# Performance work log

Measured on AMD Instinct MI355X. Metric: run time of the kernel, lower is better.

The kernel has to match this reference:

```python
"""One inference step of a hybrid autoregressive decoder trunk (DEPTH layers), prompt and sample groups sharing weights.

Layer (pre-RMSNorm, plain residual adds):
  1. parallel head groups: ONE combined input projection w_in -> [pooling-mixer channels | GLA q | GLA k | GLA v | GLA output gate | GLA forget-gate low-rank];
     mixer A = multi-scale causal pooling (4 channel groups, trailing windows 2/4/8/16, mean minus token, per-group linear map, per-channel scale);
     mixer B = gated linear attention (4 heads, dk=64, dv=128, low-rank per-key forget gate, chunked exact per-token causal recurrence, per-head RMSNorm, swish output gate);
     outputs concatenated -> ONE output projection w_out.
  2. cross-attention (4 heads) into 256 memory tokens.
  3. squared-ReLU MLP (hidden 4*D_MODEL).
Final RMSNorm after the last layer.

Inputs: x_prompt (BATCH, SEQ, D_MODEL); x_sample (DEC_BATCH, DEC_SEQ, D_MODEL);
  state_pool (DEPTH, DEC_BATCH, POOL_BUF, POOL_WIDTH): last 15 pooling-mixer input rows;
  state_gla (DEPTH, DEC_BATCH, GLA_HEADS, GLA_DK, GLA_DV): GLA recurrent state;
  cache_mem_k, cache_mem_v (DEPTH, DEC_BATCH, MEM_TOKENS, MEM_HEADS, MEM_HEAD_DIM): memory keys / values;
  mem_prompt (BATCH, MEM_TOKENS, D_MODEL); then per-layer weights with a leading DEPTH axis.
Returns (y_prompt (BATCH, SEQ, D_MODEL), y_sample (DEC_BATCH, DEC_SEQ, D_MODEL),
  state_pool_prompt (DEPTH, BATCH, POOL_BUF, POOL_WIDTH), state_gla_prompt (DEPTH, BATCH, GLA_HEADS, GLA_DK, GLA_DV),
  cache_mem_k_prompt (DEPTH, BATCH, MEM_TOKENS, MEM_HEADS, MEM_HEAD_DIM), cache_mem_v_prompt (same),
  state_pool_sample (DEPTH, DEC_BATCH, POOL_BUF, POOL_WIDTH), state_gla_sample (DEPTH, DEC_BATCH, GLA_HEADS, GLA_DK, GLA_DV)).
"""
import jax
import jax.numpy as jnp
from jax import lax

D_MODEL = 1024
BATCH = 8
SEQ = 2048
DEPTH = 1
DEC_BATCH = 128
DEC_SEQ = 1

MIX_WIDTH = D_MODEL
POOL_WIDTH = MIX_WIDTH // 2
POOL_WINDOWS = (2, 4, 8, 16)
POOL_GROUPS = len(POOL_WINDOWS)
POOL_GROUP_WIDTH = POOL_WIDTH // POOL_GROUPS
POOL_BUF = max(POOL_WINDOWS) - 1
GLA_WIDTH = MIX_WIDTH - POOL_WIDTH
GLA_HEADS = 4
GLA_DV = GLA_WIDTH // GLA_HEADS
GLA_DK = GLA_DV // 2
GLA_KEY_WIDTH = GLA_HEADS * GLA_DK
GLA_GATE_RANK = 16
GLA_GATE_NORM = 16.0
GLA_CHUNK = 64
MEM_TOKENS = 256
MEM_HEADS = 4
MEM_HEAD_DIM = D_MODEL // MEM_HEADS
D_FF = 4 * D_MODEL
EPS = 1e-6
SPLITS = (POOL_WIDTH, POOL_WIDTH + GLA_KEY_WIDTH, POOL_WIDTH + 2 * GLA_KEY_WIDTH,
          POOL_WIDTH + 2 * GLA_KEY_WIDTH + GLA_WIDTH, POOL_WIDTH + 2 * GLA_KEY_WIDTH + 2 * GLA_WIDTH)
IN_COLS = POOL_WIDTH + 2 * GLA_KEY_WIDTH + 2 * GLA_WIDTH + GLA_GATE_RANK


def _rmsnorm(x, g):
    xf = x.astype(jnp.float32)
    r = xf * lax.rsqrt(jnp.mean(xf * xf, axis=-1, keepdims=True) + EPS)
    return (r * g.astype(jnp.float32)).astype(x.dtype)


def _pool_mixer(u_ext, n_prefix, w_pool, pool_scale):
    b, length, _ = u_ext.shape
    uf = u_ext.astype(jnp.float32)
    cs = jnp.concatenate([jnp.zeros((b, 1, POOL_WIDTH), jnp.float32), jnp.cumsum(uf, axis=1)], axis=1)
    idx = jnp.arange(n_prefix, length)
    u_new = uf[:, n_prefix:]
    outs = []
    for gi, w in enumerate(POOL_WINDOWS):
        c0 = gi * POOL_GROUP_WIDTH
        c1 = c0 + POOL_GROUP_WIDTH
        lo = jnp.maximum(idx + 1 - w, 0)
        win_sum = cs[:, idx + 1, c0:c1] - cs[:, lo, c0:c1]
        count = (idx + 1 - lo).astype(jnp.float32)[None, :, None]
        pooled = win_sum / count - u_new[:, :, c0:c1]
        outs.append(jnp.einsum('btc,cd->btd', pooled, w_pool[gi].astype(jnp.float32)))
    y = jnp.concatenate(outs, axis=-1) * pool_scale.astype(jnp.float32)
    return y.astype(u_ext.dtype)


def _to_chunks(a, n_chunks, chunk):
    b, t, h, d = a.shape
    pad = n_chunks * chunk - t
    a = jnp.pad(a.astype(jnp.float32), ((0, 0), (0, pad), (0, 0), (0, 0)))
    a = a.reshape(b, n_chunks, chunk, h, d)
    return jnp.transpose(a, (1, 0, 3, 2, 4))


def _gla(q, k, v, log_f, s0):
    b, t = q.shape[:2]
    chunk = min(GLA_CHUNK, t)
    n_chunks = -(-t // chunk)
    qc, kc, vc, gc = (_to_chunks(a, n_chunks, chunk) for a in (q, k, v, log_f))
    cum = jnp.cumsum(gc, axis=3)
    cum_last = cum[:, :, :, -1:, :]
    q_dec = qc * jnp.exp(cum)
    k_inv = kc * jnp.exp(-cum)
    k_end = kc * jnp.exp(cum_last - cum)
    causal = jnp.tril(jnp.ones((chunk, chunk), jnp.float32))
    scores = jnp.einsum('nbhid,nbhjd->nbhij', q_dec, k_inv) * causal
    o_intra = jnp.einsum('nbhij,nbhjv->nbhiv', scores, vc)

    def step(state, inp):
        q_c, k_c, v_c, last_c = inp
        o_c = jnp.einsum('bhid,bhdv->bhiv', q_c, state)
        state = jnp.exp(last_c[:, :, 0, :])[..., None] * state + jnp.einsum('bhjd,bhjv->bhdv', k_c, v_c)
        return state, o_c

    s_fin, o_inter = lax.scan(step, s0.astype(jnp.float32), (q_dec, k_end, vc, cum_last))
    o = jnp.transpose(o_intra + o_inter, (1, 0, 3, 2, 4)).reshape(b, n_chunks * chunk, GLA_HEADS, GLA_DV)
    return o[:, :t], s_fin


def _mem_kv(mem, mem_norm_g, w_km, w_vm):
    b = mem.shape[0]
    mn = _rmsnorm(mem, mem_norm_g)
    mk = jnp.einsum('bmd,dc->bmc', mn, w_km).reshape(b, MEM_TOKENS, MEM_HEADS, MEM_HEAD_DIM)
    mv = jnp.einsum('bmd,dc->bmc', mn, w_vm).reshape(b, MEM_TOKENS, MEM_HEADS, MEM_HEAD_DIM)
    return mk, mv


def _layer(x, pool_prefix, gla_state, mem_k, mem_v, norm_mix_g, w_in, w_forget_up, b_forget, w_pool,
           pool_scale, gla_norm_g, w_out, norm_mem_g, w_qm, w_om, norm_ffn_g, w_up, w_down):
    b, t, _ = x.shape
    h = _rmsnorm(x, norm_mix_g)
    proj = jnp.einsum('btd,dc->btc', h, w_in)
    u, q, k, v, gate, f_low = jnp.split(proj, SPLITS, axis=-1)
    u_ext = jnp.concatenate([pool_prefix.astype(u.dtype), u], axis=1)
    pool_out = _pool_mixer(u_ext, pool_prefix.shape[1], w_pool, pool_scale)
    new_pool = u_ext[:, -POOL_BUF:]
    log_f = jax.nn.log_sigmoid((jnp.einsum('btr,rk->btk', f_low, w_forget_up) + b_forget).astype(jnp.float32)) / GLA_GATE_NORM
    q = q.reshape(b, t, GLA_HEADS, GLA_DK) * (GLA_DK ** -0.5)
    k = k.reshape(b, t, GLA_HEADS, GLA_DK)
    v = v.reshape(b, t, GLA_HEADS, GLA_DV)
    log_f = log_f.reshape(b, t, GLA_HEADS, GLA_DK)
    o, new_gla = _gla(q, k, v, log_f, gla_state)
    o = _rmsnorm(o, gla_norm_g).reshape(b, t, GLA_WIDTH).astype(x.dtype) * jax.nn.silu(gate)
    mixed = jnp.concatenate([pool_out, o], axis=-1)
    x = x + jnp.einsum('btc,cd->btd', mixed, w_out)
    hm = _rmsnorm(x, norm_mem_g)
    qm = jnp.einsum('btd,dc->btc', hm, w_qm).reshape(b, t, MEM_HEADS, MEM_HEAD_DIM)
    s = jnp.einsum('bthd,bmhd->bhtm', qm.astype(jnp.float32), mem_k.astype(jnp.float32)) * (MEM_HEAD_DIM ** -0.5)
    p = jax.nn.softmax(s, axis=-1)
    ctx = jnp.einsum('bhtm,bmhd->bthd', p, mem_v.astype(jnp.float32)).reshape(b, t, D_MODEL).astype(x.dtype)
    x = x + jnp.einsum('btc,cd->btd', ctx, w_om)
    hf = _rmsnorm(x, norm_ffn_g)
    a = jax.nn.relu(jnp.einsum('btd,df->btf', hf, w_up))
    x = x + jnp.einsum('btf,fd->btd', a * a, w_down)
    return x, new_pool, new_gla.astype(gla_state.dtype)


def setup_inputs(seed: int = 0) -> dict:
    key = jax.random.key(seed)
    ks = jax.random.split(key, 32)
    f32 = jnp.float32

    def nrm(k, shape, scale):
        return jax.random.normal(k, shape, f32) * scale

    def gain(k, shape):
        return 1.0 + 0.02 * jax.random.normal(k, shape, f32)

    L = DEPTH
    return {
        'x_prompt': nrm(ks[0], (BATCH, SEQ, D_MODEL), 1.0),
        'x_sample': nrm(ks[1], (DEC_BATCH, DEC_SEQ, D_MODEL), 1.0),
        'state_pool': nrm(ks[2], (L, DEC_BATCH, POOL_BUF, POOL_WIDTH), 1.0),
        'state_gla': nrm(ks[3], (L, DEC_BATCH, GLA_HEADS, GLA_DK, GLA_DV), 0.5),
        'cache_mem_k': nrm(ks[4], (L, DEC_BATCH, MEM_TOKENS, MEM_HEADS, MEM_HEAD_DIM), 1.0),
        'cache_mem_v': nrm(ks[5], (L, DEC_BATCH, MEM_TOKENS, MEM_HEADS, MEM_HEAD_DIM), 1.0),
        'mem_prompt': nrm(ks[6], (BATCH, MEM_TOKENS, D_MODEL), 1.0),
        'norm_mix_g': gain(ks[7], (L, D_MODEL)),
        'w_in': nrm(ks[8], (L, D_MODEL, IN_COLS), D_MODEL ** -0.5),
        'w_forget_up': nrm(ks[9], (L, GLA_GATE_RANK, GLA_KEY_WIDTH), GLA_GATE_RANK ** -0.5),
        'b_forget': nrm(ks[10], (L, GLA_KEY_WIDTH), 0.1),
        'w_pool': nrm(ks[11], (L, POOL_GROUPS, POOL_GROUP_WIDTH, POOL_GROUP_WIDTH), POOL_GROUP_WIDTH ** -0.5),
        'pool_scale': gain(ks[12], (L, POOL_WIDTH)),
        'gla_norm_g': gain(ks[13], (L, GLA_HEADS, GLA_DV)),
        'w_out': nrm(ks[14], (L, MIX_WIDTH, D_MODEL), MIX_WIDTH ** -0.5),
        'mem_norm_g': gain(ks[15], (L, D_MODEL)),
        'w_km': nrm(ks[16], (L, D_MODEL, D_MODEL), D_MODEL ** -0.5),
        'w_vm': nrm(ks[17], (L, D_MODEL, D_MODEL), D_MODEL ** -0.5),
        'norm_mem_g': gain(ks[18], (L, D_MODEL)),
        'w_qm': nrm(ks[19], (L, D_MODEL, D_MODEL), D_MODEL ** -0.5),
        'w_om': nrm(ks[20], (L, D_MODEL, D_MODEL), D_MODEL ** -0.5),
        'norm_ffn_g': gain(ks[21], (L, D_MODEL)),
        'w_up': nrm(ks[22], (L, D_MODEL, D_FF), D_MODEL ** -0.5),
        'w_down': nrm(ks[23], (L, D_FF, D_MODEL), D_FF ** -0.5),
        'norm_final_g': gain(ks[24], (D_MODEL,)),
    }


def reference(x_prompt, x_sample, state_pool, state_gla, cache_mem_k, cache_mem_v, mem_prompt,
              norm_mix_g, w_in, w_forget_up, b_forget, w_pool, pool_scale, gla_norm_g, w_out,
              mem_norm_g, w_km, w_vm, norm_mem_g, w_qm, w_om, norm_ffn_g, w_up, w_down, norm_final_g):
    b_p = x_prompt.shape[0]
    xp = x_prompt
    xs = x_sample
    pool_p, gla_p, mk_p, mv_p, pool_s, gla_s = [], [], [], [], [], []
    for l in range(DEPTH):
        lw = (norm_mix_g[l], w_in[l], w_forget_up[l], b_forget[l], w_pool[l], pool_scale[l], gla_norm_g[l],
              w_out[l], norm_mem_g[l], w_qm[l], w_om[l], norm_ffn_g[l], w_up[l], w_down[l])
        mk, mv = _mem_kv(mem_prompt, mem_norm_g[l], w_km[l], w_vm[l])
        xp, sp, sg = _layer(xp, jnp.zeros((b_p, 0, POOL_WIDTH), xp.dtype),
                            jnp.zeros((b_p, GLA_HEADS, GLA_DK, GLA_DV), xp.dtype), mk, mv, *lw)
        pool_p.append(sp)
        gla_p.append(sg)
        mk_p.append(mk)
        mv_p.append(mv)
        xs, ss, gs = _layer(xs, state_pool[l], state_gla[l], cache_mem_k[l], cache_mem_v[l], *lw)
        pool_s.append(ss)
        gla_s.append(gs)
    y_prompt = _rmsnorm(xp, norm_final_g)
    y_sample = _rmsnorm(xs, norm_final_g)
    return (y_prompt, y_sample, jnp.stack(pool_p), jnp.stack(gla_p), jnp.stack(mk_p), jnp.stack(mv_p),
            jnp.stack(pool_s), jnp.stack(gla_s))
```

## Files before the change

kernel.hip:

```cpp
#include <hip/hip_runtime.h>
#include <hip/hip_cooperative_groups.h>
#include <cstdio>
#include <cstdint>
namespace cg = cooperative_groups;
namespace pg8 {
#define PG8_LAS __attribute__((address_space(3)))
typedef unsigned short bf16_t;
typedef short bf16x8 __attribute__((ext_vector_type(8)));
typedef float f32x4 __attribute__((ext_vector_type(4)));
typedef unsigned u32x4 __attribute__((ext_vector_type(4)));
constexpr int BM = 256, BK = 64, HALF = 128, HTB = HALF * BK * 2  , STAGE_BYTES = 8 * HTB, NXCD = 8, WGM = 8;

__host__ __device__ __forceinline__ int lds_byte(int r, int c) { const int st = (r >> 4) * 2 + (c >> 5), rr = r & 15, cc = c & 31, ob = rr * 64 + cc * 2; return st * 1024 + (ob ^ (((ob >> 9) & 1) << 5)); }
__host__ __device__ __forceinline__ void stage_rc(int b, int& R, int& C) { const int st = b / 1024, sb = b % 1024, swz = sb ^ (((sb >> 9) & 1) << 5); R = (st >> 1) * 16 + swz / 64; C = (st & 1) * 32 + (swz % 64) / 2; }
__host__ __device__ __forceinline__ int perm32(int rho) { const int n = rho >> 4, i = rho & 15; return 8 * (i >> 2) + 4 * n + (i & 3); }

struct Unit { int pm, pn; };
struct Gemm { const bf16_t* A; const bf16_t* Bt; int M, N, K; };

struct StaticOrder {
    int nM, nN, nwg, G, c;
    __host__ __device__ void init(int M, int N, int G_, int c_) { nM = M / BM; nN = N / BM; nwg = nM * nN; G = G_; c = c_; }
    __host__ __device__ bool next(int i, Unit& u) const {
        const long L = (long)i * G + c; if (L >= nwg) return false;
// ... 264 lines not shown
#pragma unroll 8
    for (int i = 0; i < 32; ++i) { const int kk = 2 * i + (lane >> 5); float v = (n < nreal) ? W[(size_t)(k0 + kk) * ldw + n] : 0.f; if (gain) v *= gain[k0 + kk]; scr[kk * 33 + (lane & 31)] = v; }
    LDS_WAIT(); asm volatile("" ::: "memory");
    const int c = lane & 7;
#pragma unroll
    for (int j = 0; j < 4; ++j) { const int nn = (lane >> 3) + 8 * j; const LAS float* s = scr + (8 * c) * 33 + nn;
        u32x4 o; o.x = pk2(s[0 * 33], s[1 * 33]); o.y = pk2(s[2 * 33], s[3 * 33]); o.z = pk2(s[4 * 33], s[5 * 33]); o.w = pk2(s[6 * 33], s[7 * 33]);
        *(u32x4*)(WT + (size_t)(row_off + n0 + nn) * ldt + k0 + 8 * c) = o; }
    LDS_WAIT(); asm volatile("" ::: "memory");
}
__device__ __forceinline__ void rms_row_to_bf16(const float* xrow, bf16* orow, int lane) {
    const f32x4* xr = (const f32x4*)xrow + lane;
    f32x4 v[4]; float s = 0.f;
#pragma unroll
    for (int j = 0; j < 4; ++j) { v[j] = xr[64 * j]; s += (v[j].x * v[j].x + v[j].y * v[j].y) + (v[j].z * v[j].z + v[j].w * v[j].w); }
    const float rstd = rsqrtf(wave_sum(s) * (1.f / DM) + EPS);
    unsigned long long* o8 = (unsigned long long*)orow + lane;
#pragma unroll
    for (int j = 0; j < 4; ++j) o8[64 * j] = (unsigned long long)pk2(v[j].x * rstd, v[j].y * rstd) | ((unsigned long long)pk2(v[j].z * rstd, v[j].w * rstd) << 32);
}
__device__ __forceinline__ void p0_prologue(const Frame& F) {
    const int lane = pg8::pg8_lane_id(), tid = F.wave * 64 + lane; (void)tid;
    LAS float* scr = (LAS float*)(F.lds + F.wave * 8704);
    const int gw = F.blk * NWAVES + F.wave, NGW = F.G * NWAVES;
    constexpr int I_IN = 16 * 72, I_SQ = 16 * 32, I_OUT = 8 * 32, I_UP = 16 * 128, I_DN = 64 * 32;
    constexpr int NITEMS = I_IN + 2 * I_SQ + I_OUT + 2 * I_SQ + I_UP + I_DN;
    for (int it = gw; it < NITEMS; it += NGW) {
        int r = it;
        if (r < I_IN) { transpose_item(F.in[8], INC, INC, WSP(bf16, WS_WIN), DM, 0, F.in[7], scr, 64 * (r / 72), 32 * (r % 72), lane); continue; } r -= I_IN;
        if (r < I_SQ) { transpose_item(F.in[16], DM, DM, WSP(bf16, WS_WKV), DM, 0, F.in[15], scr, 64 * (r / 32), 32 * (r % 32), lane); continue; } r -= I_SQ;
        if (r < I_SQ) { transpose_item(F.in[17], DM, DM, WSP(bf16, WS_WKV), DM, DM, F.in[15], scr, 64 * (r / 32), 32 * (r % 32), lane); continue; } r -= I_SQ;
        if (r < I_OUT) { transpose_item(F.in[14], DM, DM, WSP(bf16, WS_WOUT), DM, 0, nullptr, scr, 512 + 64 * (r / 32), 32 * (r % 32), lane); continue; } r -= I_OUT;
        if (r < I_SQ) { transpose_item(F.in[19], DM, DM, WSP(bf16, WS_WQM), DM, 0, F.in[18], scr, 64 * (r / 32), 32 * (r % 32), lane); continue; } r -= I_SQ;
        if (r < I_SQ) { transpose_item(F.in[20], DM, DM, WSP(bf16, WS_WOM), DM, 0, nullptr, scr, 64 * (r / 32), 32 * (r % 32), lane); continue; } r -= I_SQ;
        if (r < I_UP) { transpose_item(F.in[22], FF, FF, WSP(bf16, WS_WUP), DM, 0, F.in[21], scr, 64 * (r / 128), 32 * (r % 128), lane); continue; } r -= I_UP;
        transpose_item(F.in[23], DM, DM, WSP(bf16, WS_WDN), FF, 0, nullptr, scr, 64 * (r / 32), 32 * (r % 32), lane);
    }
    { const float* wp = F.in[11]; const float* ps = F.in[12]; const float* wo = F.in[14]; bf16* wt = WSP(bf16, WS_WOUT);
      for (int idx = F.blk * 512 + tid; idx < 512 * 1024; idx += F.G * 512) { const int n = idx & 1023, kc = idx >> 10, g = kc >> 7;
          const float* wpr = wp + (size_t)kc * 128; const float* psr = ps + g * 128; const float* wor = wo + (size_t)(g * 128) * DM + n; float s = 0.f;
#pragma unroll 8
          for (int d = 0; d < 128; ++d) s += wpr[d] * psr[d] * wor[(size_t)d * DM];
          wt[(size_t)n * DM + kc] = (bf16)(pk2(s, 0.f) & 0xffffu); } }
    for (int m = gw; m < MP; m += NGW) rms_row_to_bf16(F.in[0] + (size_t)m * DM, WSP(bf16, WS_H) + (size_t)m * DM, lane);
    for (int m = gw; m < NB * 256; m += NGW) rms_row_to_bf16(F.in[6] + (size_t)m * DM, WSP(bf16, WS_MN) + (size_t)m * DM, lane);
}

template <bool NORM, class Epi>
__device__ __forceinline__ void skinny_gemm(const Frame& F, const float* A, int lda, const bf16* Bt, int ldb, int K, int nslab, int ksplit, const Epi& E) {
    const int lane = pg8::pg8_lane_id(), tid = F.wave * 64 + lane; (void)tid;
    const int fr = lane & 15, fq = lane >> 4;
    for (int item = F.blk; item < nslab * ksplit; item += F.G) {
        const int slab = item % nslab, ks = item / nslab;
        const float* ap = A + (size_t)(F.wave * 16 + fr) * lda + (size_t)ks * K + fq * 8;
        const bf16* bp = Bt + (size_t)(slab * 16 + fr) * ldb + (size_t)ks * K + fq * 8;
        f32x4 acc = {0.f, 0.f, 0.f, 0.f}; float ss = 0.f;
#pragma unroll 8
        for (int k0 = 0; k0 < K; k0 += 32) {
            const f32x4 a0 = *(const f32x4*)(ap + k0), a1 = *(const f32x4*)(ap + k0 + 4);
            const bf16x8 b = *(const bf16x8*)(bp + k0);
            if (NORM) ss += ((a0[0] * a0[0] + a0[1] * a0[1]) + (a0[2] * a0[2] + a0[3] * a0[3])) + ((a1[0] * a1[0] + a1[1] * a1[1]) + (a1[2] * a1[2] + a1[3] * a1[3]));
            u32x4 aw; aw.x = pk2(a0[0], a0[1]); aw.y = pk2(a0[2], a0[3]); aw.z = pk2(a1[0], a1[1]); aw.w = pk2(a1[2], a1[3]);
            acc = mfma16(b, __builtin_bit_cast(bf16x8, aw), acc);
        }
        if (NORM) { ss += __shfl_xor(ss, 16); ss += __shfl_xor(ss, 32); acc = acc * rsqrtf(ss / (float)K + EPS); }
        E(F.wave * 16 + fr, slab * 16 + fq * 4, ks, acc);
    }
}
struct SEpiStore { float* O; int ldc; float scale; __device__ __forceinline__ void operator()(int row, int col, int, f32x4 v) const { *(f32x4*)(O + (size_t)row * ldc + col) = v * scale; } };
struct SEpiPart  { float* O; __device__ __forceinline__ void operator()(int row, int col, int ks, f32x4 v) const { *(f32x4*)(O + ((size_t)ks * MS + row) * DM + col) = v; } };
struct SEpiRes   { const float* base; float* O; __device__ __forceinline__ void operator()(int row, int col, int, f32x4 v) const { const f32x4 b = *(const f32x4*)(base + (size_t)row * DM + col); *(f32x4*)(O + (size_t)row * DM + col) = b + v; } };
struct SEpiRelu2 { float* O; __device__ __forceinline__ void operator()(int row, int col, int, f32x4 v) const { f32x4 o;
#pragma unroll
    for (int e = 0; e < 4; ++e) { const float a = fmaxf(v[e], 0.f); o[e] = a * a; } *(f32x4*)(O + (size_t)row * FF + col) = o; } };
__device__ __forceinline__ void p2_pool_prompt(const Frame& F) {
    const bf16* proj = WSP(const bf16, WS_PROJ); bf16* mixed = WSP(bf16, WS_H);
    const int lane = pg8::pg8_lane_id(), tid = F.wave * 64 + lane; (void)tid;
    const int c8 = (tid & 63) * 8, g = c8 >> 7, w = 2 << g;
    for (int it = F.blk; it < MP / 8; it += F.G) {
        const int row = it * 8 + F.wave, t = row & (SEQ - 1), b = row >> 11, cnt = (t + 1 < w) ? (t + 1) : w;
        const u32x4 u0 = *(const u32x4*)(proj + (size_t)row * INP + c8);
        float s[8]; s[0] = bflo(u0.x); s[1] = bfhi(u0.x); s[2] = bflo(u0.y); s[3] = bfhi(u0.y); s[4] = bflo(u0.z); s[5] = bfhi(u0.z); s[6] = bflo(u0.w); s[7] = bfhi(u0.w);
        float un[8];
#pragma unroll
        for (int e = 0; e < 8; ++e) un[e] = s[e];
        for (int j = 1; j < cnt; ++j) { const u32x4 uj = *(const u32x4*)(proj + (size_t)(row - j) * INP + c8);
            s[0] += bflo(uj.x); s[1] += bfhi(uj.x); s[2] += bflo(uj.y); s[3] += bfhi(uj.y); s[4] += bflo(uj.z); s[5] += bfhi(uj.z); s[6] += bflo(uj.w); s[7] += bfhi(uj.w); }
        const float inv = 1.f / (float)cnt;
        u32x4 o; o.x = pk2(s[0] * inv - un[0], s[1] * inv - un[1]); o.y = pk2(s[2] * inv - un[2], s[3] * inv - un[3]); o.z = pk2(s[4] * inv - un[4], s[5] * inv - un[5]); o.w = pk2(s[6] * inv - un[6], s[7] * inv - un[7]);
        *(u32x4*)(mixed + (size_t)row * DM + c8) = o;
        if (t >= SEQ - 15) { float* sp = F.out + O_SPP + ((size_t)b * 15 + (t - (SEQ - 15))) * 512 + c8; *(f32x4*)sp = (f32x4){un[0], un[1], un[2], un[3]}; *(f32x4*)(sp + 4) = (f32x4){un[4], un[5], un[6], un[7]}; }
    }
}
__device__ __forceinline__ void p2_gla_local(const Frame& F) {
    const bf16* proj = WSP(const bf16, WS_PROJ); float* GL = WSP(float, WS_GL); float* CUM = WSP(float, WS_CUM);
    LAS float* fl = (LAS float*)(F.lds);
    LAS float* segt = (LAS float*)(F.lds + 4096);
    LAS bf16* Aop = (LAS bf16*)(F.lds + 8192);
    LAS bf16* Bop = (LAS bf16*)(F.lds + 8192 + 9216);
    const int lane = pg8::pg8_lane_id(), tid = F.wave * 64 + lane; const int wave = F.wave, fr = lane & 15, fq = lane >> 4;
    for (int unit = F.blk; unit < 1024; unit += F.G) {
        const int b = unit >> 7, n = (unit >> 2) & 31, h = unit & 3; const size_t r0 = (size_t)b * SEQ + n * 64;
        for (int e = tid; e < 1024; e += 512) fl[e] = bf2f(proj[(r0 + (e >> 4)) * INP + C_F + (e & 15)]);
        const int d = tid & 63, seg = tid >> 6;
        float wf[16];
#pragma unroll
        for (int r = 0; r < 16; ++r) wf[r] = F.in[9][r * 256 + h * 64 + d];
        const float bias = F.in[10][h * 64 + d];
        __syncthreads();
        float cum[8]; float run = 0.f;
// ... 188 lines not shown
#pragma unroll
                for (int r = 0; r < 4; ++r) { e[r] = __expf(sacc[mi][2 * s][r] - mx); e[4 + r] = __expf(sacc[mi][2 * s + 1][r] - mx); }
                sm += ((e[0] + e[1]) + (e[2] + e[3])) + ((e[4] + e[5]) + (e[6] + e[7]));
                u32x4 w; w.x = pk2(e[0], e[1]); w.y = pk2(e[2], e[3]); w.z = pk2(e[4], e[5]); w.w = pk2(e[6], e[7]); pf[mi][s] = __builtin_bit_cast(bf16x8, w); }
            sm += __shfl_xor(sm, 16); sm += __shfl_xor(sm, 32); inv[mi] = 1.f / sm; }
        __syncthreads();
#pragma unroll 4
        for (int p = tid; p < 8192; p += 512) { const int d = p >> 5, piece = p & 31; *(LAS u32x4*)(L + d * KST + piece * 8) = *(const u32x4*)(vg + d * 256 + piece * 8); }
        __syncthreads();
#pragma unroll
        for (int nj = 0; nj < 16; ++nj) { f32x4 o0 = {0.f, 0.f, 0.f, 0.f}, o1 = {0.f, 0.f, 0.f, 0.f};
#pragma unroll
            for (int s = 0; s < 8; ++s) { const LAS bf16* vp = L + (nj * 16 + fr) * KST + (2 * s) * 16 + fq * 4;
                const u32x2 lo = *(const LAS u32x2*)vp, hi = *(const LAS u32x2*)(vp + 16); u32x4 w; w.x = lo.x; w.y = lo.y; w.z = hi.x; w.w = hi.y; const bf16x8 vf = __builtin_bit_cast(bf16x8, w);
                o0 = mfma16(vf, pf[0][s], o0); o1 = mfma16(vf, pf[1][s], o1); }
            const int d0 = h * 256 + nj * 16 + fq * 4;
            u32x2 w0; w0.x = pk2(o0[0] * inv[0], o0[1] * inv[0]); w0.y = pk2(o0[2] * inv[0], o0[3] * inv[0]); *(u32x2*)(CTX + (row0 + fr) * DM + d0) = w0;
            u32x2 w1; w1.x = pk2(o1[0] * inv[1], o1[1] * inv[1]); w1.y = pk2(o1[2] * inv[1], o1[3] * inv[1]); *(u32x2*)(CTX + (row0 + 16 + fr) * DM + d0) = w1; }
        __syncthreads();
    }
}
__device__ __forceinline__ void s_attn(const Frame& F) {
    const float* qsb = WSP(const float, WS_QS); float* ctxs = WSP(float, WS_CTXS); const float* ck = F.in[4]; const float* cv = F.in[5];
    LAS float* qv = (LAS float*)F.lds; LAS float* sc = qv + 256; LAS float* part = sc + 256;
    const int lane = pg8::pg8_lane_id(), tid = F.wave * 64 + lane; const int wave = F.wave;
    for (int it = F.blk; it < MS * 4; it += F.G) { const int b = it >> 2, h = it & 3;
        if (tid < 256) qv[tid] = qsb[(size_t)b * DM + h * 256 + tid];
        __syncthreads();
        const f32x4 q4 = *(const LAS f32x4*)(qv + lane * 4);
        const float* kb = ck + ((size_t)b * 256 * 4 + h) * 256 + lane * 4;
#pragma unroll 8
        for (int i = 0; i < 32; ++i) { const int m = wave * 32 + i; const f32x4 k4 = *(const f32x4*)(kb + (size_t)m * 1024);
            const float s = wave_sum((k4[0] * q4[0] + k4[1] * q4[1]) + (k4[2] * q4[2] + k4[3] * q4[3])); if (lane == 0) sc[m] = s; }
        __syncthreads();
        const f32x4 s4 = *(const LAS f32x4*)(sc + lane * 4);
        const float mx = wave_max(fmaxf(fmaxf(s4[0], s4[1]), fmaxf(s4[2], s4[3])));
        const f32x4 e4 = {__expf(s4[0] - mx), __expf(s4[1] - mx), __expf(s4[2] - mx), __expf(s4[3] - mx)};
        const float isum = 1.f / wave_sum((e4[0] + e4[1]) + (e4[2] + e4[3]));
        const float* vb = cv + ((size_t)b * 256 * 4 + h) * 256 + lane * 4;
        f32x4 acc = {0.f, 0.f, 0.f, 0.f};
#pragma unroll 2
        for (int io = 0; io < 8; ++io) {
#pragma unroll
            for (int r = 0; r < 4; ++r) { const int m = wave * 32 + io * 4 + r; const f32x4 v4 = *(const f32x4*)(vb + (size_t)m * 1024);
                const float p = __shfl(e4[r], wave * 8 + io) * isum; acc += v4 * p; } }
        *(LAS f32x4*)(part + wave * 256 + lane * 4) = acc;
        __syncthreads();
        if (tid < 256) { float o = 0.f;
#pragma unroll
            for (int w = 0; w < 8; ++w) o += part[w * 256 + tid];
            ctxs[(size_t)b * DM + h * 256 + tid] = o; }
        __syncthreads();
    }
}
__device__ __forceinline__ void final_norm_prompt(const Frame& F) {
    const int lane = pg8::pg8_lane_id(), tid = F.wave * 64 + lane; (void)tid;
    const int gw = F.blk * NWAVES + F.wave, NGW = F.G * NWAVES; const f32x4* g4 = (const f32x4*)F.in[24] + lane;
    for (int m = gw; m < MP; m += NGW) { f32x4* xr = (f32x4*)(F.out + O_YP + (size_t)m * DM) + lane; f32x4 v[4]; float s = 0.f;
#pragma unroll
        for (int j = 0; j < 4; ++j) { v[j] = xr[64 * j]; s += (v[j].x * v[j].x + v[j].y * v[j].y) + (v[j].z * v[j].z + v[j].w * v[j].w); }
        const float rstd = rsqrtf(wave_sum(s) * (1.f / DM) + EPS);
#pragma unroll
        for (int j = 0; j < 4; ++j) xr[64 * j] = v[j] * rstd * g4[64 * j]; }
}
__device__ __forceinline__ void final_norm_sample(const Frame& F) {
    const int lane = pg8::pg8_lane_id(), tid = F.wave * 64 + lane; (void)tid;
    const int gw = F.blk * NWAVES + F.wave, NGW = F.G * NWAVES; const f32x4* g4 = (const f32x4*)F.in[24] + lane; const float* parts = WSP(const float, WS_PARTS);
    for (int m = gw; m < MS; m += NGW) { f32x4* xr = (f32x4*)(F.out + O_YS + (size_t)m * DM) + lane; f32x4 v[4]; float s = 0.f;
#pragma unroll
        for (int j = 0; j < 4; ++j) { v[j] = xr[64 * j];
#pragma unroll
            for (int ks = 0; ks < 4; ++ks) v[j] += ((const f32x4*)(parts + ((size_t)ks * MS + m) * DM) + lane)[64 * j];
            s += (v[j].x * v[j].x + v[j].y * v[j].y) + (v[j].z * v[j].z + v[j].w * v[j].w); }
        const float rstd = rsqrtf(wave_sum(s) * (1.f / DM) + EPS);
#pragma unroll
        for (int j = 0; j < 4; ++j) xr[64 * j] = v[j] * rstd * g4[64 * j]; }
}
#ifndef MK_N_LAUNCHES
#define MK_N_LAUNCHES 1
#endif
constexpr int N_PHASES = 12;
struct Args { const float* in[25]; float* out; unsigned char* ws; int ph_lo, ph_hi; };
struct RotOrder {
    pg8::StaticOrder S;
    __device__ void init(int M, int N, int G, int c, int rot) { S.init(M, N, G, (c + G - (rot % G)) % G); }
    __device__ bool next(int i, pg8::Unit& u) const { return S.next(i, u); }
    __device__ __forceinline__ void a_ready(const pg8::Unit&) const {}
    __device__ __forceinline__ void done(const pg8::Unit&) const {}
};
__device__ __forceinline__ void grid_bar(unsigned* ctr, unsigned target) {
    asm volatile("s_waitcnt vmcnt(0) lgkmcnt(0)" ::: "memory");
    __syncthreads();
    if (__builtin_amdgcn_readfirstlane((int)threadIdx.x >> 6) == 0 && pg8::pg8_lane_id() == 0) {
        __builtin_amdgcn_fence(__ATOMIC_RELEASE, "agent");
        asm volatile("s_waitcnt vmcnt(0)" ::: "memory");
        __hip_atomic_fetch_add(ctr, 1u, __ATOMIC_RELAXED, __HIP_MEMORY_SCOPE_AGENT);
        unsigned spins = 0;
        while (__hip_atomic_load(ctr, __ATOMIC_RELAXED, __HIP_MEMORY_SCOPE_AGENT) < target) { __builtin_amdgcn_s_sleep(2); if (++spins > (1u << 24)) break; }
        __builtin_amdgcn_fence(__ATOMIC_ACQUIRE, "agent");
        asm volatile("s_waitcnt vmcnt(0)" ::: "memory");
    }
    __syncthreads();
}
__global__ void __launch_bounds__(NWAVES * 64, 2) mk_fwd(Args args) {
    extern __shared__ __attribute__((aligned(16))) unsigned char lds_raw[];
    Frame F;
    F.lds = (LAS unsigned char*)lds_raw;
    F.wave = __builtin_amdgcn_readfirstlane((int)threadIdx.x >> 6);
    F.G = gridDim.x; F.blk = blockIdx.x;
#pragma unroll
    for (int i = 0; i < 25; ++i) F.in[i] = args.in[i];
    F.out = args.out; F.ws = args.ws;
    const int lo = args.ph_lo, hi = args.ph_hi;
#define IN(k) (lo <= (k) && (k) < hi)
    unsigned nbar = 0; unsigned* const barw = (unsigned*)args.ws;
    if (hi - lo > 1) cg::this_grid().sync();
#define SEAM(k) do { if (IN(k) && IN((k) + 1)) { ++nbar; grid_bar(barw, nbar * (unsigned)F.G); } } while (0)
    typedef pg8::bf16_t pb;
    if (IN(0)) { p0_prologue(F); __syncthreads(); }
    SEAM(0);
    if (IN(1)) {
        { SEpiStore E{WSP(float, WS_PROJS), INC, 1.f}; skinny_gemm<true>(F, F.in[1], DM, WSP(const bf16, WS_WIN), DM, DM, INC / 16, 1, E); }
        { pg8::Gemm g{WSP(const pb, WS_H), WSP(const pb, WS_WIN), MP, INP, DM}; pg8::StaticOrder S; S.init(MP, INP, F.G, F.blk);
          pg8::EpiPlainBf16 E{WSP(pb, WS_PROJ), INP}; pg8::gemm_phase<pg8::EpiPlainBf16, pg8::StaticOrder, true, true>(F.lds, F.wave, g, S, E); }
        { pg8::Gemm g{WSP(const pb, WS_MN), WSP(const pb, WS_WKV), NB * 256, 2048, DM}; RotOrder S; S.init(NB * 256, 2048, F.G, F.blk, 64);
          pg8::EpiKV E{F.out + O_KP, F.out + O_VP, WSP(pb, WS_KB), WSP(pb, WS_VT)}; pg8::gemm_phase<pg8::EpiKV, RotOrder, true, true>(F.lds, F.wave, g, S, E); }
    }
    SEAM(1);
    if (IN(2)) { s_mixers(F); p2_pool_prompt(F); p2_gla_local(F); }
    SEAM(2);
    if (IN(3)) {
        { SEpiRes E{F.in[1], F.out + O_YS}; skinny_gemm<false>(F, WSP(const float, WS_MIXS), DM, WSP(const bf16, WS_WOUT), DM, DM, DM / 16, 1, E); }
        p3_gla_scan(F);
    }
    SEAM(3);
    if (IN(4)) {
        { SEpiStore E{WSP(float, WS_QS), DM, 0.0625f}; skinny_gemm<true>(F, F.out + O_YS, DM, WSP(const bf16, WS_WQM), DM, DM, DM / 16, 1, E); }
        p4_gla_out(F);
    }
    SEAM(4);
    if (IN(5)) {
        s_attn(F);
        { pg8::Gemm g{WSP(const pb, WS_H), WSP(const pb, WS_WOUT), MP, DM, DM}; pg8::StaticOrder S; S.init(MP, DM, F.G, F.blk);
          pg8::EpiRes<true, true> E{F.in[0], F.out + O_YP, WSP(pb, WS_XB), WSP(float, WS_SSQ1)}; pg8::gemm_phase<pg8::EpiRes<true, true>, pg8::StaticOrder, true, true>(F.lds, F.wave, g, S, E); }
    }
    SEAM(5);
    if (IN(6)) {
        { SEpiRes E{F.out + O_YS, F.out + O_YS}; skinny_gemm<false>(F, WSP(const float, WS_CTXS), DM, WSP(const bf16, WS_WOM), DM, DM, DM / 16, 1, E); }
        { pg8::Gemm g{WSP(const pb, WS_XB), WSP(const pb, WS_WQM), MP, DM, DM}; pg8::StaticOrder S; S.init(MP, DM, F.G, F.blk);
          pg8::EpiScale<0> E{WSP(pb, WS_Q), DM, WSP(const float, WS_SSQ1), 0.0625f}; pg8::gemm_phase<pg8::EpiScale<0>, pg8::StaticOrder, true, true>(F.lds, F.wave, g, S, E); }
    }
    SEAM(6);
    if (IN(7)) {
        { SEpiRelu2 E{WSP(float, WS_HFFS)}; skinny_gemm<true>(F, F.out + O_YS, DM, WSP(const bf16, WS_WUP), DM, DM, FF / 16, 1, E); }
        __syncthreads();
        p7_attn_prompt(F);
    }
    SEAM(7);
    if (IN(8)) {
        { SEpiPart E{WSP(float, WS_PARTS)}; skinny_gemm<false>(F, WSP(const float, WS_HFFS), FF, WSP(const bf16, WS_WDN), FF, DM, DM / 16, 4, E); }
        { pg8::Gemm g{WSP(const pb, WS_CTX), WSP(const pb, WS_WOM), MP, DM, DM}; pg8::StaticOrder S; S.init(MP, DM, F.G, F.blk);
          pg8::EpiRes<true, true> E{F.out + O_YP, F.out + O_YP, WSP(pb, WS_XB), WSP(float, WS_SSQ2)}; pg8::gemm_phase<pg8::EpiRes<true, true>, pg8::StaticOrder, true, true>(F.lds, F.wave, g, S, E); }
    }
    SEAM(8);
    if (IN(9)) {
        final_norm_sample(F);
        { pg8::Gemm g{WSP(const pb, WS_XB), WSP(const pb, WS_WUP), MP, FF, DM}; pg8::StaticOrder S; S.init(MP, FF, F.G, F.blk);
          pg8::EpiScale<1> E{WSP(pb, WS_HFF), FF, WSP(const float, WS_SSQ2), 1.f}; pg8::gemm_phase<pg8::EpiScale<1>, pg8::StaticOrder, true, true>(F.lds, F.wave, g, S, E); }
    }
    SEAM(9);
    if (IN(10)) {
        pg8::Gemm g{WSP(const pb, WS_HFF), WSP(const pb, WS_WDN), MP, DM, FF}; pg8::StaticOrder S; S.init(MP, DM, F.G, F.blk);
        pg8::EpiRes<false, false> E{F.out + O_YP, F.out + O_YP, nullptr, nullptr}; pg8::gemm_phase<pg8::EpiRes<false, false>, pg8::StaticOrder, true, true>(F.lds, F.wave, g, S, E);
    }
    SEAM(10);
    if (IN(11)) final_norm_prompt(F);
#undef IN
#undef SEAM
}

extern "C" void kernel_launch(void* const* d_in, const int* in_sizes, int n_in, void* d_out, int out_size, void* d_ws, size_t ws_size, hipStream_t stream) {
    static int grid = 0;
    if (grid == 0) {
        if (n_in != 25 || ws_size < WS_END) { fprintf(stderr, "kernel_launch: unexpected inputs (n_in %d, ws %zu)\n", n_in, ws_size); grid = -1; return; }
        int dev = 0, cus = 0, per_cu = 0;
        hipGetDevice(&dev); hipDeviceGetAttribute(&cus, hipDeviceAttributeMultiprocessorCount, dev);
        if (hipFuncSetAttribute((const void*)mk_fwd, hipFuncAttributeMaxDynamicSharedMemorySize, LDS_BYTES) != hipSuccess) { fprintf(stderr, "kernel_launch: hipFuncSetAttribute failed\n"); grid = -1; return; }
        if (hipOccupancyMaxActiveBlocksPerMultiprocessor(&per_cu, (const void*)mk_fwd, NWAVES * 64, LDS_BYTES) != hipSuccess || per_cu < 1) { fprintf(stderr, "kernel_launch: occupancy query says %d\n", per_cu); per_cu = 1; }
        (void)hipGetLastError();
        grid = cus * 1;
        fprintf(stderr, "kernel_launch: grid %d (cus %d, per_cu %d)\n", grid, cus, per_cu);
    }
    if (grid < 0) return;
    if (hipMemsetAsync(d_ws, 0, 256, stream) != hipSuccess) { fprintf(stderr, "kernel_launch: memset failed\n"); return; }
    Args a{};
    for (int i = 0; i < 25; ++i) a.in[i] = (const float*)d_in[i];
    a.out = (float*)d_out; a.ws = (unsigned char*)d_ws;
#if MK_N_LAUNCHES == 1
    a.ph_lo = 0; a.ph_hi = N_PHASES;
    void* kargs[] = {&a};
    hipError_t e = hipLaunchCooperativeKernel((const void*)mk_fwd, dim3(grid), dim3(NWAVES * 64), kargs, LDS_BYTES, stream);
    if (e != hipSuccess) fprintf(stderr, "cooperative launch failed: %s (grid %d)\n", hipGetErrorString(e), grid);
#else
    for (int p = 0; p < N_PHASES; ++p) { a.ph_lo = p; a.ph_hi = p + 1; hipLaunchKernelGGL(mk_fwd, dim3(grid), dim3(NWAVES * 64), LDS_BYTES, stream, a); }
#endif
}
```

Measured before the change: 1.237 ms.

## Use hierarchical XCD grid barrier, tile pooled w_out fold, online-softmax sample attention

The flat atomic grid barrier is replaced by a two-level barrier: blocks first count in per-XCD, then one leader per XCD meets at a top-level counter. This is meant to cut cross-die atomic contention at each phase seam. The pooling-mixer w_out fold now stages its tiles in LDS and computes 16 outputs per thread instead of doing a strided scalar dot per element. The sample cross-attention uses per-wave online softmax with batched K/V loads, and the pooling window sum is fully unrolled with predicated loads. A REPX replay macro is also added for timing, but it is off by default.

```diff
diff --git a/kernel.hip b/kernel.hip
--- a/kernel.hip
+++ b/kernel.hip
@@ -310,6 +310,25 @@
 __device__ __forceinline__ void p0_prologue(const Frame& F) {
     const int lane = pg8::pg8_lane_id(), tid = F.wave * 64 + lane; (void)tid;
     LAS float* scr = (LAS float*)(F.lds + F.wave * 8704);
+    { const float* wp = F.in[11]; const float* ps = F.in[12]; const float* wo = F.in[14]; bf16* wt = WSP(bf16, WS_WOUT);
+      LAS float* Wp = (LAS float*)F.lds; LAS float* Wo = (LAS float*)(F.lds + 65536);
+      for (int it = F.blk; it < 64; it += F.G) { const int g = it >> 4, n0 = (it & 15) * 64;
+#pragma unroll
+          for (int i = 0; i < 8; ++i) { const int i4 = (i * 512 + tid) * 4; *(LAS f32x4*)(Wp + i4) = *(const f32x4*)(wp + (size_t)g * 16384 + i4); }
+#pragma unroll
+          for (int i = 0; i < 16; ++i) { const int e = i * 512 + tid, d = e >> 6, nn = e & 63; Wo[e] = wo[(size_t)(g * 128 + d) * DM + n0 + nn] * ps[g * 128 + d]; }
+          __syncthreads();
+          const int n = tid & 63; float acc[16];
+#pragma unroll
+          for (int ci = 0; ci < 16; ++ci) acc[ci] = 0.f;
+#pragma unroll 2
+          for (int d4 = 0; d4 < 32; ++d4) { const float a0 = Wo[(d4 * 4 + 0) * 64 + n], a1 = Wo[(d4 * 4 + 1) * 64 + n], a2 = Wo[(d4 * 4 + 2) * 64 + n], a3 = Wo[(d4 * 4 + 3) * 64 + n];
+#pragma unroll
+              for (int ci = 0; ci < 16; ++ci) { const f32x4 w4 = *(const LAS f32x4*)(Wp + (F.wave * 16 + ci) * 128 + d4 * 4); acc[ci] += (w4[0] * a0 + w4[1] * a1) + (w4[2] * a2 + w4[3] * a3); } }
+          u32x4* dst = (u32x4*)(wt + (size_t)(n0 + n) * DM + g * 128 + F.wave * 16);
+          dst[0] = (u32x4){pk2(acc[0], acc[1]), pk2(acc[2], acc[3]), pk2(acc[4], acc[5]), pk2(acc[6], acc[7])};
+          dst[1] = (u32x4){pk2(acc[8], acc[9]), pk2(acc[10], acc[11]), pk2(acc[12], acc[13]), pk2(acc[14], acc[15])};
+          __syncthreads(); } }
     const int gw = F.blk * NWAVES + F.wave, NGW = F.G * NWAVES;
     constexpr int I_IN = 16 * 72, I_SQ = 16 * 32, I_OUT = 8 * 32, I_UP = 16 * 128, I_DN = 64 * 32;
     constexpr int NITEMS = I_IN + 2 * I_SQ + I_OUT + 2 * I_SQ + I_UP + I_DN;
@@ -324,12 +343,6 @@
         if (r < I_UP) { transpose_item(F.in[22], FF, FF, WSP(bf16, WS_WUP), DM, 0, F.in[21], scr, 64 * (r / 128), 32 * (r % 128), lane); continue; } r -= I_UP;
         transpose_item(F.in[23], DM, DM, WSP(bf16, WS_WDN), FF, 0, nullptr, scr, 64 * (r / 32), 32 * (r % 32), lane);
     }
-    { const float* wp = F.in[11]; const float* ps = F.in[12]; const float* wo = F.in[14]; bf16* wt = WSP(bf16, WS_WOUT);
-      for (int idx = F.blk * 512 + tid; idx < 512 * 1024; idx += F.G * 512) { const int n = idx & 1023, kc = idx >> 10, g = kc >> 7;
-          const float* wpr = wp + (size_t)kc * 128; const float* psr = ps + g * 128; const float* wor = wo + (size_t)(g * 128) * DM + n; float s = 0.f;
-#pragma unroll 8
-          for (int d = 0; d < 128; ++d) s += wpr[d] * psr[d] * wor[(size_t)d * DM];
-          wt[(size_t)n * DM + kc] = (bf16)(pk2(s, 0.f) & 0xffffu); } }
     for (int m = gw; m < MP; m += NGW) rms_row_to_bf16(F.in[0] + (size_t)m * DM, WSP(bf16, WS_H) + (size_t)m * DM, lane);
     for (int m = gw; m < NB * 256; m += NGW) rms_row_to_bf16(F.in[6] + (size_t)m * DM, WSP(bf16, WS_MN) + (size_t)m * DM, lane);
 }
@@ -372,8 +385,11 @@
         float un[8];
 #pragma unroll
         for (int e = 0; e < 8; ++e) un[e] = s[e];
-        for (int j = 1; j < cnt; ++j) { const u32x4 uj = *(const u32x4*)(proj + (size_t)(row - j) * INP + c8);
-            s[0] += bflo(uj.x); s[1] += bfhi(uj.x); s[2] += bflo(uj.y); s[3] += bfhi(uj.y); s[4] += bflo(uj.z); s[5] += bfhi(uj.z); s[6] += bflo(uj.w); s[7] += bfhi(uj.w); }
+        u32x4 uj[15];
+#pragma unroll
+        for (int j = 1; j < 16; ++j) { uj[j - 1] = (u32x4){0u, 0u, 0u, 0u}; if (j < cnt) uj[j - 1] = *(const u32x4*)(proj + (size_t)(row - j) * INP + c8); }
+#pragma unroll
+        for (int j = 0; j < 15; ++j) { s[0] += bflo(uj[j].x); s[1] += bfhi(uj[j].x); s[2] += bflo(uj[j].y); s[3] += bfhi(uj[j].y); s[4] += bflo(uj[j].z); s[5] += bfhi(uj[j].z); s[6] += bflo(uj[j].w); s[7] += bfhi(uj[j].w); }
         const float inv = 1.f / (float)cnt;
         u32x4 o; o.x = pk2(s[0] * inv - un[0], s[1] * inv - un[1]); o.y = pk2(s[2] * inv - un[2], s[3] * inv - un[3]); o.z = pk2(s[4] * inv - un[4], s[5] * inv - un[5]); o.w = pk2(s[6] * inv - un[6], s[7] * inv - un[7]);
         *(u32x4*)(mixed + (size_t)row * DM + c8) = o;
@@ -608,34 +624,32 @@
 }
 __device__ __forceinline__ void s_attn(const Frame& F) {
     const float* qsb = WSP(const float, WS_QS); float* ctxs = WSP(float, WS_CTXS); const float* ck = F.in[4]; const float* cv = F.in[5];
-    LAS float* qv = (LAS float*)F.lds; LAS float* sc = qv + 256; LAS float* part = sc + 256;
+    LAS float* part = (LAS float*)F.lds; LAS float* ml = part + 8 * 256;
     const int lane = pg8::pg8_lane_id(), tid = F.wave * 64 + lane; const int wave = F.wave;
     for (int it = F.blk; it < MS * 4; it += F.G) { const int b = it >> 2, h = it & 3;
-        if (tid < 256) qv[tid] = qsb[(size_t)b * DM + h * 256 + tid];
-        __syncthreads();
-        const f32x4 q4 = *(const LAS f32x4*)(qv + lane * 4);
-        const float* kb = ck + ((size_t)b * 256 * 4 + h) * 256 + lane * 4;
-#pragma unroll 8
-        for (int i = 0; i < 32; ++i) { const int m = wave * 32 + i; const f32x4 k4 = *(const f32x4*)(kb + (size_t)m * 1024);
-            const float s = wave_sum((k4[0] * q4[0] + k4[1] * q4[1]) + (k4[2] * q4[2] + k4[3] * q4[3])); if (lane == 0) sc[m] = s; }
-        __syncthreads();
-        const f32x4 s4 = *(const LAS f32x4*)(sc + lane * 4);
-        const float mx = wave_max(fmaxf(fmaxf(s4[0], s4[1]), fmaxf(s4[2], s4[3])));
-        const f32x4 e4 = {__expf(s4[0] - mx), __expf(s4[1] - mx), __expf(s4[2] - mx), __expf(s4[3] - mx)};
-        const float isum = 1.f / wave_sum((e4[0] + e4[1]) + (e4[2] + e4[3]));
-        const float* vb = cv + ((size_t)b * 256 * 4 + h) * 256 + lane * 4;
-        f32x4 acc = {0.f, 0.f, 0.f, 0.f};
-#pragma unroll 2
-        for (int io = 0; io < 8; ++io) {
-#pragma unroll
-            for (int r = 0; r < 4; ++r) { const int m = wave * 32 + io * 4 + r; const f32x4 v4 = *(const f32x4*)(vb + (size_t)m * 1024);
-                const float p = __shfl(e4[r], wave * 8 + io) * isum; acc += v4 * p; } }
-        *(LAS f32x4*)(part + wave * 256 + lane * 4) = acc;
-        __syncthreads();
-        if (tid < 256) { float o = 0.f;
-#pragma unroll
-            for (int w = 0; w < 8; ++w) o += part[w * 256 + tid];
-            ctxs[(size_t)b * DM + h * 256 + tid] = o; }
+        const f32x4 q4 = *(const f32x4*)(qsb + (size_t)b * DM + h * 256 + lane * 4);
+        const float* kb = ck + ((size_t)b * 256 * 4 + h) * 256 + lane * 4 + (size_t)(wave * 32) * 1024;
+        const float* vb = cv + ((size_t)b * 256 * 4 + h) * 256 + lane * 4 + (size_t)(wave * 32) * 1024;
+        float mrun = -3.0e38f, l = 0.f; f32x4 acc = {0.f, 0.f, 0.f, 0.f};
+#pragma unroll 1
+        for (int i0 = 0; i0 < 32; i0 += 8) { f32x4 k4[8], v4[8]; float sc[8];
+#pragma unroll
+            for (int u = 0; u < 8; ++u) { k4[u] = *(const f32x4*)(kb + (size_t)(i0 + u) * 1024); v4[u] = *(const f32x4*)(vb + (size_t)(i0 + u) * 1024); }
+            float mx = mrun;
+#pragma unroll
+            for (int u = 0; u < 8; ++u) { sc[u] = wave_sum((k4[u][0] * q4[0] + k4[u][1] * q4[1]) + (k4[u][2] * q4[2] + k4[u][3] * q4[3])); mx = fmaxf(mx, sc[u]); }
+            const float rescale = __expf(mrun - mx); l *= rescale; acc = acc * rescale; mrun = mx;
+#pragma unroll
+            for (int u = 0; u < 8; ++u) { const float p = __expf(sc[u] - mx); l += p; acc += v4[u] * p; } }
+        *(LAS f32x4*)(part + wave * 256 + lane * 4) = acc; if (lane == 0) { ml[wave * 2] = mrun; ml[wave * 2 + 1] = l; }
+        __syncthreads();
+        if (tid < 256) { float M = -3.0e38f;
+#pragma unroll
+            for (int w = 0; w < 8; ++w) M = fmaxf(M, ml[w * 2]);
+            float o = 0.f, L = 0.f;
+#pragma unroll
+            for (int w = 0; w < 8; ++w) { const float e = __expf(ml[w * 2] - M); L += e * ml[w * 2 + 1]; o += e * part[w * 256 + tid]; }
+            ctxs[(size_t)b * DM + h * 256 + tid] = o / L; }
         __syncthreads();
     }
 }
@@ -662,10 +676,82 @@
 #pragma unroll
         for (int j = 0; j < 4; ++j) xr[64 * j] = v[j] * rstd * g4[64 * j]; }
 }
+#define RLX_AGENT __ATOMIC_RELAXED, __HIP_MEMORY_SCOPE_AGENT
+#define XB_TMO      128
+#define XB_XCNT(j)  (256  + 64 * (j))
+#define XB_XSUB(j)  (1280 + 64 * (j))
+#define XB_XGEN(j)  (2304 + 64 * (j))
+#define XB_TOP      3328
+#define XB_TOPGEN   3392
+#define XCD_BAR_WORDS 3456
+#define XB_SPIN_CAP (1u << 18)
+
+__device__ __forceinline__ unsigned xb_ld(unsigned* p)              { return __hip_atomic_load(p, __ATOMIC_RELAXED, __HIP_MEMORY_SCOPE_AGENT); }
+__device__ __forceinline__ unsigned xb_add(unsigned* p, unsigned v) { return __hip_atomic_fetch_add(p, v, __ATOMIC_RELAXED, __HIP_MEMORY_SCOPE_AGENT); }
+__device__ __forceinline__ unsigned xb_xcc_id() { return (unsigned)__builtin_amdgcn_s_getreg((3 << 11) | 20) & 0xFu; }
+#define XB_SPIN(cond, bar) do { unsigned _sp = 0; while (cond) { __builtin_amdgcn_s_sleep(1); \
+    if ((++_sp & 255u) == 0u) { if (xb_ld(&(bar)[XB_TMO])) break; if (_sp > XB_SPIN_CAP) { atomicAdd(&(bar)[XB_TMO], 1u); break; } } } } while (0)
+
+struct XcdBarrier {
+    unsigned* bar; unsigned x;
+    volatile LAS unsigned* st;
+};
+
+__device__ __forceinline__ XcdBarrier xcd_barrier_post(unsigned* bar, volatile LAS unsigned* st, bool t0) {
+    XcdBarrier b; b.bar = bar; b.x = xb_xcc_id(); b.st = st;
+    if (t0) (void)xb_add(&bar[XB_XCNT(b.x)], 1u);
+    return b;
+}
+__device__ __forceinline__ void xcd_barrier_complete(unsigned* bar, unsigned x, unsigned& nloc, unsigned& nx) {
+    const unsigned G = gridDim.x * gridDim.y * gridDim.z;
+    unsigned sum, cnt, mine, sp = 0u;
+    for (;;) {
+        sum = 0u; cnt = 0u; mine = 0u;
+#pragma unroll
+        for (unsigned j = 0; j < 16; ++j) { const unsigned c = xb_ld(&bar[XB_XCNT(j)]); sum += c; cnt += (c > 0u) ? 1u : 0u; mine = (j == x) ? c : mine; }
+        if (sum == G) break;
+        __builtin_amdgcn_s_sleep(1);
+        if ((++sp & 255u) == 0u) { if (xb_ld(&bar[XB_TMO])) break; if (sp > XB_SPIN_CAP) { atomicAdd(&bar[XB_TMO], 1u); break; } }
+    }
+    nloc = mine > 0u ? mine : 1u; nx = cnt > 0u ? cnt : 1u;
+}
+
+__device__ __forceinline__ void xcd_barrier(const XcdBarrier& b, int wave) {
+    asm volatile("s_waitcnt vmcnt(0)" ::: "memory");
+    __syncthreads();
+    if (wave == 0 && pg8::pg8_lane_id() == 0) {
+        unsigned* bar = b.bar;
+        __builtin_amdgcn_s_waitcnt(0);
+        unsigned nloc = b.st[0], nx = b.st[1];
+        if (nloc == 0u) { xcd_barrier_complete(bar, b.x, nloc, nx); b.st[0] = nloc; b.st[1] = nx; }
+        const unsigned old = xb_add(&bar[XB_XSUB(b.x)], 1u);
+        const unsigned gen = old / nloc;
+        if (old + 1u == (gen + 1u) * nloc) {
+            __builtin_amdgcn_fence(__ATOMIC_RELEASE, "agent");
+            asm volatile("s_waitcnt vmcnt(0)" ::: "memory");
+            const unsigned og = xb_add(&bar[XB_TOP], 1u);
+            const unsigned tg = og / nx;
+            if (og + 1u == (tg + 1u) * nx) xb_add(&bar[XB_TOPGEN], 1u);
+            else XB_SPIN(xb_ld(&bar[XB_TOPGEN]) == tg, bar);
+            __builtin_amdgcn_fence(__ATOMIC_ACQUIRE, "agent");
+            xb_add(&bar[XB_XGEN(b.x)], 1u);
+            asm volatile("s_waitcnt vmcnt(0)" ::: "memory");
+        } else {
+            XB_SPIN(xb_ld(&bar[XB_XGEN(b.x)]) == gen, bar);
+            __builtin_amdgcn_fence(__ATOMIC_ACQUIRE, "agent");
+            asm volatile("s_waitcnt vmcnt(0)" ::: "memory");
+        }
+    }
+    __syncthreads();
+}
 #ifndef MK_N_LAUNCHES
 #define MK_N_LAUNCHES 1
 #endif
 constexpr int N_PHASES = 12;
+#ifndef REPX
+#define REPX 0
+#endif
+#define RX(bit) for (int rx_ = 0; rx_ < 1 + ((REPX >> (bit)) & 1); ++rx_)
 struct Args { const float* in[25]; float* out; unsigned char* ws; int ph_lo, ph_hi; };
 struct RotOrder {
     pg8::StaticOrder S;
@@ -674,20 +760,6 @@
     __device__ __forceinline__ void a_ready(const pg8::Unit&) const {}
     __device__ __forceinline__ void done(const pg8::Unit&) const {}
 };
-__device__ __forceinline__ void grid_bar(unsigned* ctr, unsigned target) {
-    asm volatile("s_waitcnt vmcnt(0) lgkmcnt(0)" ::: "memory");
-    __syncthreads();
-    if (__builtin_amdgcn_readfirstlane((int)threadIdx.x >> 6) == 0 && pg8::pg8_lane_id() == 0) {
-        __builtin_amdgcn_fence(__ATOMIC_RELEASE, "agent");
-        asm volatile("s_waitcnt vmcnt(0)" ::: "memory");
-        __hip_atomic_fetch_add(ctr, 1u, __ATOMIC_RELAXED, __HIP_MEMORY_SCOPE_AGENT);
-        unsigned spins = 0;
-        while (__hip_atomic_load(ctr, __ATOMIC_RELAXED, __HIP_MEMORY_SCOPE_AGENT) < target) { __builtin_amdgcn_s_sleep(2); if (++spins > (1u << 24)) break; }
-        __builtin_amdgcn_fence(__ATOMIC_ACQUIRE, "agent");
-        asm volatile("s_waitcnt vmcnt(0)" ::: "memory");
-    }
-    __syncthreads();
-}
 __global__ void __launch_bounds__(NWAVES * 64, 2) mk_fwd(Args args) {
     extern __shared__ __attribute__((aligned(16))) unsigned char lds_raw[];
     Frame F;
@@ -699,68 +771,73 @@
     F.out = args.out; F.ws = args.ws;
     const int lo = args.ph_lo, hi = args.ph_hi;
 #define IN(k) (lo <= (k) && (k) < hi)
-    unsigned nbar = 0; unsigned* const barw = (unsigned*)args.ws;
-    if (hi - lo > 1) cg::this_grid().sync();
-#define SEAM(k) do { if (IN(k) && IN((k) + 1)) { ++nbar; grid_bar(barw, nbar * (unsigned)F.G); } } while (0)
+    volatile LAS unsigned* bst = (volatile LAS unsigned*)(F.lds + 143360);
+    { const int l0 = pg8::pg8_lane_id(); if (F.wave == 0 && l0 < 2) bst[l0] = 0u; }
+    __syncthreads();
+    XcdBarrier bar = xcd_barrier_post((unsigned*)args.ws, bst, F.wave == 0 && pg8::pg8_lane_id() == 0);
+    if (lo < 0) cg::this_grid().sync();
+#define GRID_BAR() xcd_barrier(bar, F.wave)
+#define SEAM(k) do { if (IN(k) && IN((k) + 1)) GRID_BAR(); } while (0)
     typedef pg8::bf16_t pb;
-    if (IN(0)) { p0_prologue(F); __syncthreads(); }
+    if (IN(0)) { constexpr int rep = 0; (void)rep; p0_prologue(F); __syncthreads(); }
     SEAM(0);
-    if (IN(1)) {
-        { SEpiStore E{WSP(float, WS_PROJS), INC, 1.f}; skinny_gemm<true>(F, F.in[1], DM, WSP(const bf16, WS_WIN), DM, DM, INC / 16, 1, E); }
+    if (IN(1)) { constexpr int rep = 0; (void)rep;
+        RX(10) { SEpiStore E{WSP(float, WS_PROJS), INC, 1.f}; skinny_gemm<true>(F, F.in[1], DM, WSP(const bf16, WS_WIN), DM, DM, INC / 16, 1, E); }
         { pg8::Gemm g{WSP(const pb, WS_H), WSP(const pb, WS_WIN), MP, INP, DM}; pg8::StaticOrder S; S.init(MP, INP, F.G, F.blk);
           pg8::EpiPlainBf16 E{WSP(pb, WS_PROJ), INP}; pg8::gemm_phase<pg8::EpiPlainBf16, pg8::StaticOrder, true, true>(F.lds, F.wave, g, S, E); }
         { pg8::Gemm g{WSP(const pb, WS_MN), WSP(const pb, WS_WKV), NB * 256, 2048, DM}; RotOrder S; S.init(NB * 256, 2048, F.G, F.blk, 64);
           pg8::EpiKV E{F.out + O_KP, F.out + O_VP, WSP(pb, WS_KB), WSP(pb, WS_VT)}; pg8::gemm_phase<pg8::EpiKV, RotOrder, true, true>(F.lds, F.wave, g, S, E); }
     }
     SEAM(1);
-    if (IN(2)) { s_mixers(F); p2_pool_prompt(F); p2_gla_local(F); }
+    if (IN(2)) { constexpr int rep = 0; (void)rep; RX(7) s_mixers(F); RX(6) p2_pool_prompt(F); RX(5) p2_gla_local(F); }
     SEAM(2);
-    if (IN(3)) {
+    if (IN(3)) { constexpr int rep = 0; (void)rep;
         { SEpiRes E{F.in[1], F.out + O_YS}; skinny_gemm<false>(F, WSP(const float, WS_MIXS), DM, WSP(const bf16, WS_WOUT), DM, DM, DM / 16, 1, E); }
-        p3_gla_scan(F);
+        RX(2) p3_gla_scan(F);
     }
     SEAM(3);
-    if (IN(4)) {
-        { SEpiStore E{WSP(float, WS_QS), DM, 0.0625f}; skinny_gemm<true>(F, F.out + O_YS, DM, WSP(const bf16, WS_WQM), DM, DM, DM / 16, 1, E); }
-        p4_gla_out(F);
+    if (IN(4)) { constexpr int rep = 0; (void)rep;
+        RX(4) { SEpiStore E{WSP(float, WS_QS), DM, 0.0625f}; skinny_gemm<true>(F, F.out + O_YS, DM, WSP(const bf16, WS_WQM), DM, DM, DM / 16, 1, E); }
+        RX(3) p4_gla_out(F);
     }
     SEAM(4);
-    if (IN(5)) {
-        s_attn(F);
+    if (IN(5)) { constexpr int rep = 0; (void)rep;
+        RX(9) s_attn(F);
         { pg8::Gemm g{WSP(const pb, WS_H), WSP(const pb, WS_WOUT), MP, DM, DM}; pg8::StaticOrder S; S.init(MP, DM, F.G, F.blk);
           pg8::EpiRes<true, true> E{F.in[0], F.out + O_YP, WSP(pb, WS_XB), WSP(float, WS_SSQ1)}; pg8::gemm_phase<pg8::EpiRes<true, true>, pg8::StaticOrder, true, true>(F.lds, F.wave, g, S, E); }
     }
     SEAM(5);
-    if (IN(6)) {
-        { SEpiRes E{F.out + O_YS, F.out + O_YS}; skinny_gemm<false>(F, WSP(const float, WS_CTXS), DM, WSP(const bf16, WS_WOM), DM, DM, DM / 16, 1, E); }
+    if (IN(6)) { constexpr int rep = 0; (void)rep;
+        if (rep == 0) { SEpiRes E{F.out + O_YS, F.out + O_YS}; skinny_gemm<false>(F, WSP(const float, WS_CTXS), DM, WSP(const bf16, WS_WOM), DM, DM, DM / 16, 1, E); }
         { pg8::Gemm g{WSP(const pb, WS_XB), WSP(const pb, WS_WQM), MP, DM, DM}; pg8::StaticOrder S; S.init(MP, DM, F.G, F.blk);
           pg8::EpiScale<0> E{WSP(pb, WS_Q), DM, WSP(const float, WS_SSQ1), 0.0625f}; pg8::gemm_phase<pg8::EpiScale<0>, pg8::StaticOrder, true, true>(F.lds, F.wave, g, S, E); }
     }
     SEAM(6);
-    if (IN(7)) {
-        { SEpiRelu2 E{WSP(float, WS_HFFS)}; skinny_gemm<true>(F, F.out + O_YS, DM, WSP(const bf16, WS_WUP), DM, DM, FF / 16, 1, E); }
-        __syncthreads();
-        p7_attn_prompt(F);
+    if (IN(7)) { constexpr int rep = 0; (void)rep;
+        RX(0) { SEpiRelu2 E{WSP(float, WS_HFFS)}; skinny_gemm<true>(F, F.out + O_YS, DM, WSP(const bf16, WS_WUP), DM, DM, FF / 16, 1, E); }
+        __syncthreads();
+        RX(1) p7_attn_prompt(F);
     }
     SEAM(7);
-    if (IN(8)) {
+    if (IN(8)) { constexpr int rep = 0; (void)rep;
         { SEpiPart E{WSP(float, WS_PARTS)}; skinny_gemm<false>(F, WSP(const float, WS_HFFS), FF, WSP(const bf16, WS_WDN), FF, DM, DM / 16, 4, E); }
         { pg8::Gemm g{WSP(const pb, WS_CTX), WSP(const pb, WS_WOM), MP, DM, DM}; pg8::StaticOrder S; S.init(MP, DM, F.G, F.blk);
           pg8::EpiRes<true, true> E{F.out + O_YP, F.out + O_YP, WSP(pb, WS_XB), WSP(float, WS_SSQ2)}; pg8::gemm_phase<pg8::EpiRes<true, true>, pg8::StaticOrder, true, true>(F.lds, F.wave, g, S, E); }
     }
     SEAM(8);
-    if (IN(9)) {
-        final_norm_sample(F);
+    if (IN(9)) { constexpr int rep = 0; (void)rep;
+        if (rep == 0) final_norm_sample(F);
         { pg8::Gemm g{WSP(const pb, WS_XB), WSP(const pb, WS_WUP), MP, FF, DM}; pg8::StaticOrder S; S.init(MP, FF, F.G, F.blk);
           pg8::EpiScale<1> E{WSP(pb, WS_HFF), FF, WSP(const float, WS_SSQ2), 1.f}; pg8::gemm_phase<pg8::EpiScale<1>, pg8::StaticOrder, true, true>(F.lds, F.wave, g, S, E); }
     }
     SEAM(9);
-    if (IN(10)) {
+    if (IN(10)) { constexpr int rep = 0; (void)rep;
         pg8::Gemm g{WSP(const pb, WS_HFF), WSP(const pb, WS_WDN), MP, DM, FF}; pg8::StaticOrder S; S.init(MP, DM, F.G, F.blk);
         pg8::EpiRes<false, false> E{F.out + O_YP, F.out + O_YP, nullptr, nullptr}; pg8::gemm_phase<pg8::EpiRes<false, false>, pg8::StaticOrder, true, true>(F.lds, F.wave, g, S, E);
     }
     SEAM(10);
     if (IN(11)) final_norm_prompt(F);
+    if ((REPX >> 8) & 1) { for (int q = 0; q < 4; ++q) { GRID_BAR(); } }
 #undef IN
 #undef SEAM
 }
@@ -778,7 +855,7 @@
         fprintf(stderr, "kernel_launch: grid %d (cus %d, per_cu %d)\n", grid, cus, per_cu);
     }
     if (grid < 0) return;
-    if (hipMemsetAsync(d_ws, 0, 256, stream) != hipSuccess) { fprintf(stderr, "kernel_launch: memset failed\n"); return; }
+    if (hipMemsetAsync(d_ws, 0, 16384, stream) != hipSuccess) { fprintf(stderr, "kernel_launch: memset failed\n"); return; }
     Args a{};
     for (int i = 0; i < 25; ++i) a.in[i] = (const float*)d_in[i];
     a.out = (float*)d_out; a.ws = (unsigned char*)d_ws;
```

Result: faster. 1.005 ms (-18.7%).
